# Optimization experiments

Hardware: AMD Instinct MI355X
Metric: run time of the kernel (lower is better)

## Reference

```python
"""Two-layer hybrid decoder trunk in the parallel head-group (Hymba-style) pattern.

16 learned meta tokens are prepended to x (BATCH, SEQ, D_MODEL); every layer then does
  x = x + RMSNorm_post( W_out [ mLSTM_heads(u) ; MLA_heads(u) ] ),  u = RMSNorm_pre(x)
  x = x + RMSNorm_post( SwiGLU( RMSNorm_pre(x) ) )
where [mLSTM ; MLA] both read columns of ONE combined input projection u @ w_in.
The meta positions are dropped at the end: output (BATCH, SEQ, D_MODEL).
"""
import jax, jax.numpy as jnp
from jax import lax

D_MODEL = 4096
BATCH = 1
SEQ = 16384
DEPTH = 2

N_META = 16
MIX_W = D_MODEL
M_HEADS = 4
M_W = MIX_W // 2
M_V = M_W // M_HEADS
M_QK = M_V // 2
M_CHUNK = 64
CONV_W = 4
A_HEADS = 16
A_W = MIX_W - M_W
A_V = A_W // A_HEADS
NOPE = 128
ROPE = 64
Q_LORA = 1536
KV_LORA = 512
Q_BLOCK = 128
ROPE_THETA = 10000.0
NORM_EPS = 1e-6
D_FF = -(-8 * D_MODEL // (3 * 256)) * 256
IN_SIZES = (M_HEADS * M_QK, M_HEADS * M_QK, M_W, M_W, M_HEADS, M_HEADS, Q_LORA, KV_LORA, ROPE)
N_IN = sum(IN_SIZES)
NEG_SCORE = -1e30


def rmsnorm(x, g):
    xf = x.astype(jnp.float32)
    y = xf * lax.rsqrt(jnp.mean(xf * xf, axis=-1, keepdims=True) + NORM_EPS)
    return (y * g.astype(jnp.float32)).astype(x.dtype)


def split_cols(z):
    idx, acc = [], 0
    for s in IN_SIZES[:-1]:
        acc += s
        idx.append(acc)
    return jnp.split(z, idx, axis=-1)


def apply_rope(x, cos, sin):
    half = x.shape[-1] // 2
    x1 = x[..., :half].astype(jnp.float32)
    x2 = x[..., half:].astype(jnp.float32)
    return jnp.concatenate([x1 * cos - x2 * sin, x1 * sin + x2 * cos], axis=-1).astype(x.dtype)


def causal_dwconv(x, w):
    k_w, c = w.shape
    return lax.conv_general_dilated(x, w[:, None, :].astype(x.dtype), window_strides=(1,),
                                    padding=((k_w - 1, 0),), dimension_numbers=('NWC', 'WIO', 'NWC'),
                                    feature_group_count=c)


def mlstm_chunkwise(q, k, v, log_i, log_f):
    B, H, Lp, dk = q.shape
    dv = v.shape[-1]
    nc = Lp // M_CHUNK

    def chunks(t):
        return jnp.moveaxis(t.reshape(B, H, nc, M_CHUNK, *t.shape[3:]), 2, 0)

    tril = jnp.tril(jnp.ones((M_CHUNK, M_CHUNK), dtype=bool))

    def step(carry, xs):
        C, n, m = carry
        qc, kc, vc, li, lf = xs
        qf = qc.astype(jnp.float32)
        kf = kc.astype(jnp.float32)
        vf = vc.astype(jnp.float32)
        b = jnp.cumsum(lf, axis=-1)
        g = b[..., -1]
        d = jnp.where(tril, b[..., :, None] - b[..., None, :] + li[..., None, :], -jnp.inf)
        inter = b + m[..., None]
        m_t = jnp.maximum(inter, jnp.max(d, axis=-1))
        w_inter = jnp.exp(inter - m_t)
        s = jnp.einsum('bhtd,bhsd->bhts', qf, kf) * jnp.exp(d - m_t[..., None])
        num = w_inter[..., None] * jnp.einsum('bhtd,bhde->bhte', qf, C) + jnp.einsum('bhts,bhse->bhte', s, vf)
        den = w_inter * jnp.einsum('bhtd,bhd->bht', qf, n) + jnp.sum(s, axis=-1)
        h = num / jnp.maximum(jnp.abs(den), jnp.exp(-m_t))[..., None]
        a = g[..., None] - b + li
        m_new = jnp.maximum(g + m, jnp.max(a, axis=-1))
        decay = jnp.exp(g + m - m_new)
        wk = kf * jnp.exp(a - m_new[..., None])[..., None]
        C_new = decay[..., None, None] * C + jnp.einsum('bhsd,bhse->bhde', wk, vf)
        n_new = decay[..., None] * n + jnp.sum(wk, axis=2)
        return (C_new, n_new, m_new), h

    init = (jnp.zeros((B, H, dk, dv), jnp.float32), jnp.zeros((B, H, dk), jnp.float32),
            jnp.zeros((B, H), jnp.float32))
    xs = (chunks(q), chunks(k), chunks(v), chunks(log_i), chunks(log_f))
    _, h = lax.scan(step, init, xs)
    return jnp.moveaxis(h, 0, 2).reshape(B, H, Lp, dv)


def mlstm_group(q_in, k_in, v_in, o_pre, i_pre, f_pre, conv_w, b_gates, g_mnorm):
    B, L, _ = v_in.shape
    qk = jax.nn.silu(causal_dwconv(jnp.concatenate([q_in, k_in], axis=-1), conv_w))
    q, k = jnp.split(qk, 2, axis=-1)
    pad = (-L) % M_CHUNK

    def heads(t, dim):
        t = t.reshape(B, L, M_HEADS, dim).transpose(0, 2, 1, 3)
        return jnp.pad(t, ((0, 0), (0, 0), (pad, 0), (0, 0)))

    def gate_pad(t, fill):
        return jnp.pad(jnp.transpose(t, (0, 2, 1)), ((0, 0), (0, 0), (pad, 0)), constant_values=fill)

    log_i = gate_pad(i_pre.astype(jnp.float32) + b_gates[:M_HEADS].astype(jnp.float32), -jnp.inf)
    log_f = gate_pad(jax.nn.log_sigmoid(f_pre.astype(jnp.float32) + b_gates[M_HEADS:].astype(jnp.float32)), 0.0)
    h = mlstm_chunkwise(heads(q, M_QK) * (M_QK ** -0.5), heads(k, M_QK), heads(v_in, M_V), log_i, log_f)
    h = h[:, :, pad:].transpose(0, 2, 1, 3)
    h = rmsnorm(h, g_mnorm.reshape(M_HEADS, M_V))
    return (jax.nn.sigmoid(o_pre.astype(jnp.float32)) * h.reshape(B, L, M_W)).astype(v_in.dtype)


def mla_group(c_q, c_kv, k_rope, g_cq, w_uq, g_ckv, w_ukv, cos, sin):
    B, L, _ = c_q.shape
    q = (rmsnorm(c_q, g_cq) @ w_uq).reshape(B, L, A_HEADS, NOPE + ROPE)
    q = jnp.concatenate([q[..., :NOPE], apply_rope(q[..., NOPE:], cos[:, None, :], sin[:, None, :])], axis=-1)
    kv = (rmsnorm(c_kv, g_ckv) @ w_ukv).reshape(B, L, A_HEADS, NOPE + A_V)
    kr = apply_rope(k_rope, cos, sin)
    k = jnp.concatenate([kv[..., :NOPE], jnp.broadcast_to(kr[:, :, None, :], (B, L, A_HEADS, ROPE))], axis=-1)
    v = kv[..., NOPE:]
    pad = (-L) % Q_BLOCK
    Lp = L + pad
    nb = Lp // Q_BLOCK

    def prep(t):
        return jnp.pad(t, ((0, 0), (pad, 0), (0, 0), (0, 0))).transpose(0, 2, 1, 3)

    q, k, v = prep(q), prep(k), prep(v)
    q_blocks = jnp.moveaxis(q.reshape(B, A_HEADS, nb, Q_BLOCK, NOPE + ROPE), 2, 0)
    key_pos = jnp.arange(Lp)
    key_ok = key_pos >= pad
    scale = (NOPE + ROPE) ** -0.5

    def attend(args):
        qb, start = args
        s = jnp.einsum('bhqd,bhkd->bhqk', qb, k, preferred_element_type=jnp.float32) * scale
        q_pos = start + jnp.arange(Q_BLOCK)
        mask = (key_pos[None, :] <= q_pos[:, None]) & key_ok[None, :]
        p = jax.nn.softmax(jnp.where(mask, s, NEG_SCORE), axis=-1)
        return jnp.einsum('bhqk,bhkd->bhqd', p.astype(v.dtype), v)

    o = lax.map(attend, (q_blocks, jnp.arange(nb) * Q_BLOCK))
    o = jnp.moveaxis(o, 0, 2).reshape(B, A_HEADS, Lp, A_V)[:, :, pad:]
    return o.transpose(0, 2, 1, 3).reshape(B, L, A_W)


def hybrid_layer(x, cos, sin, g_mix_pre, w_in, conv_w, b_gates, g_mnorm, g_cq, w_uq, g_ckv, w_ukv,
                 w_out, g_mix_post, g_ffn_pre, w_gu, w_down, g_ffn_post):
    u = rmsnorm(x, g_mix_pre)
    mq, mk, mv, mo, mi, mf, cq, ckv, kr = split_cols(u @ w_in)
    h_m = mlstm_group(mq, mk, mv, mo, mi, mf, conv_w, b_gates, g_mnorm)
    h_a = mla_group(cq, ckv, kr, g_cq, w_uq, g_ckv, w_ukv, cos, sin)
    mix = jnp.concatenate([h_m, h_a.astype(h_m.dtype)], axis=-1) @ w_out
    x = x + rmsnorm(mix, g_mix_post)
    gate, up = jnp.split(rmsnorm(x, g_ffn_pre) @ w_gu, 2, axis=-1)
    y = (jax.nn.silu(gate) * up) @ w_down
    return x + rmsnorm(y, g_ffn_post)


def setup_inputs(seed: int = 0) -> dict:
    key = jax.random.key(seed)
    ks = jax.random.split(key, 20)
    f32 = jnp.float32

    def nrm(k, shape, scale):
        return jax.random.normal(k, shape, f32) * scale

    def gain(k, shape):
        return 1.0 + 0.05 * jax.random.normal(k, shape, f32)

    f_bias = jnp.linspace(3.0, 6.0, M_HEADS, dtype=f32)[None, :] + 0.1 * jax.random.normal(ks[8], (DEPTH, M_HEADS), f32)
    i_bias = 0.1 * jax.random.normal(ks[9], (DEPTH, M_HEADS), f32)
    return {
        'x': nrm(ks[0], (BATCH, SEQ, D_MODEL), 1.0),
        'meta': nrm(ks[1], (N_META, D_MODEL), 1.0),
        'g_mix_pre': gain(ks[2], (DEPTH, D_MODEL)),
        'w_in': nrm(ks[3], (DEPTH, D_MODEL, N_IN), D_MODEL ** -0.5),
        'conv_w': nrm(ks[4], (DEPTH, CONV_W, 2 * M_HEADS * M_QK), CONV_W ** -0.5),
        'b_gates': jnp.concatenate([i_bias, f_bias], axis=-1),
        'g_mnorm': gain(ks[5], (DEPTH, M_W)),
        'g_cq': gain(ks[6], (DEPTH, Q_LORA)),
        'w_uq': nrm(ks[7], (DEPTH, Q_LORA, A_HEADS * (NOPE + ROPE)), Q_LORA ** -0.5),
        'g_ckv': gain(ks[10], (DEPTH, KV_LORA)),
        'w_ukv': nrm(ks[11], (DEPTH, KV_LORA, A_HEADS * (NOPE + A_V)), KV_LORA ** -0.5),
        'w_out': nrm(ks[12], (DEPTH, MIX_W, D_MODEL), MIX_W ** -0.5),
        'g_mix_post': gain(ks[13], (DEPTH, D_MODEL)),
        'g_ffn_pre': gain(ks[14], (DEPTH, D_MODEL)),
        'w_gu': nrm(ks[15], (DEPTH, D_MODEL, 2 * D_FF), D_MODEL ** -0.5),
        'w_down': nrm(ks[16], (DEPTH, D_FF, D_MODEL), D_FF ** -0.5),
        'g_ffn_post': gain(ks[17], (DEPTH, D_MODEL)),
    }


def reference(x, meta, g_mix_pre, w_in, conv_w, b_gates, g_mnorm, g_cq, w_uq, g_ckv, w_ukv,
              w_out, g_mix_post, g_ffn_pre, w_gu, w_down, g_ffn_post):
    B = x.shape[0]
    h = jnp.concatenate([jnp.broadcast_to(meta[None].astype(x.dtype), (B, N_META, D_MODEL)), x], axis=1)
    L = h.shape[1]
    pos = jnp.arange(L, dtype=jnp.float32)
    inv_freq = ROPE_THETA ** (-jnp.arange(ROPE // 2, dtype=jnp.float32) / (ROPE // 2))
    ang = pos[:, None] * inv_freq[None, :]
    cos, sin = jnp.cos(ang), jnp.sin(ang)
    for l in range(DEPTH):
        h = hybrid_layer(h, cos, sin, g_mix_pre[l], w_in[l], conv_w[l], b_gates[l], g_mnorm[l], g_cq[l],
                         w_uq[l], g_ckv[l], w_ukv[l], w_out[l], g_mix_post[l], g_ffn_pre[l], w_gu[l],
                         w_down[l], g_ffn_post[l])
    return h[:, N_META:]
```

## Files before the change

kernel.hip:

```cpp
#include <hip/hip_runtime.h>
#include <cstdio>
#include <cstdint>

#ifndef MK_PER_PHASE
#define MK_PER_PHASE 0
#endif

#define LAS __attribute__((address_space(3)))
typedef unsigned short bf16_t;
typedef short bf16x8 __attribute__((ext_vector_type(8)));
typedef short s16x4 __attribute__((ext_vector_type(4)));
typedef float f32x4 __attribute__((ext_vector_type(4)));
typedef float f32x16 __attribute__((ext_vector_type(16)));
typedef unsigned u32x4 __attribute__((ext_vector_type(4)));
typedef unsigned u32x2 __attribute__((ext_vector_type(2)));

constexpr int DM = 4096, SEQ = 16384, NMETA = 16;
constexpr int RFIRST = 240;
constexpr int R = 16640;
constexpr int NIN = 8448;
constexpr int ZQ = 0, ZK = 1024, ZV = 2048, ZO = 4096, ZCQ = 6144, ZCKV = 7680, ZKR = 8192, ZGI = 8256, ZGF = 8260;
constexpr int NIN_SRC = 8264;
constexpr int QL = 1536, KVL = 512, NQF = 3072, NKVF = 4096;
constexpr int DFF = 11008, NGU = 22016;
constexpr float EPS = 1e-6f;
constexpr int NCHUNK = R / 64;
constexpr int NQB = R / 256;

constexpr size_t MiB = 1u << 20;
constexpr size_t WS_CTL = 0, CTL_BYTES = 1 * MiB;
constexpr size_t WS_COS = 2 * MiB, WS_SIN = 5 * MiB;
constexpr size_t WS_LI = 8 * MiB, WS_LF = 9 * MiB;
constexpr size_t SZ_WIN = (size_t)NIN * DM * 2, SZ_WUQ = (size_t)NQF * QL * 2, SZ_WUKV = (size_t)NKVF * KVL * 2,
                 SZ_WOUT = (size_t)DM * DM * 2, SZ_WGU = (size_t)NGU * DM * 2, SZ_WDN = (size_t)DM * DFF * 2;
constexpr size_t SZ_WL = SZ_WIN + SZ_WUQ + SZ_WUKV + SZ_WOUT + SZ_WGU + SZ_WDN;
constexpr size_t WS_W = 16 * MiB;
constexpr size_t WS_HRES = WS_W + 2 * SZ_WL;
constexpr size_t WS_U = WS_HRES + (size_t)R * DM * 4;
constexpr size_t WS_Z = WS_U + (size_t)R * DM * 2;
constexpr size_t WS_QC = WS_Z + (size_t)R * NIN * 2;
constexpr size_t WS_KC = WS_QC + (size_t)R * 1024 * 2;
constexpr size_t WS_CQN = WS_KC + (size_t)R * 1024 * 2;
constexpr size_t WS_CKVN = WS_CQN + (size_t)R * QL * 2;
constexpr size_t WS_KRR = WS_CKVN + (size_t)R * KVL * 2;
constexpr size_t WS_QF = WS_KRR + (size_t)R * 64 * 2;
constexpr size_t WS_KVF = WS_QF + (size_t)R * NQF * 2;
constexpr size_t WS_HM = WS_KVF + (size_t)R * NKVF * 2;
constexpr size_t WS_HCAT = WS_HM + (size_t)R * 2048 * 4;
constexpr size_t WS_END = WS_HCAT + (size_t)R * DM * 2;
static_assert((size_t)R * DFF * 2 <= WS_CKVN - WS_Z, "act overlay fits in z|qc|kc|cqn");
constexpr int CW_BAR = 4096;
constexpr int CW_Q = 16384;

__device__ __forceinline__ float bf2f(unsigned short b) { return __uint_as_float(((unsigned)b) << 16); }
__device__ __forceinline__ float bflo(unsigned w) { return __uint_as_float(w << 16); }
__device__ __forceinline__ float bfhi(unsigned w) { return __uint_as_float(w & 0xffff0000u); }
__device__ __forceinline__ unsigned cvt_pk_bf16(float lo, float hi) { unsigned r; asm volatile("v_cvt_pk_bf16_f32 %0, %1, %2" : "=v"(r) : "v"(lo), "v"(hi)); return r; }
__device__ __forceinline__ unsigned short f2bf(float f) { return (unsigned short)(cvt_pk_bf16(f, 0.f) & 0xffffu); }
__device__ __forceinline__ float wave_sum(float v) {
#pragma unroll
    for (int o = 1; o < 64; o <<= 1) v += __shfl_xor(v, o);
    return v;
}
__device__ __forceinline__ float fexp(float x) { return __builtin_amdgcn_exp2f(x * 1.4426950408889634f); }
__device__ __forceinline__ int opaque(int x) { asm volatile("" : "+v"(x)); return x; }
#define LDS_WAIT() asm volatile("s_waitcnt lgkmcnt(0)" ::: "memory")
#define SBAR() __builtin_amdgcn_sched_barrier(0)

#define XB_TMO      128
#define XB_XCNT(j)  (256  + 64 * (j))
#define XB_XSUB(j)  (1280 + 64 * (j))
#define XB_XGEN(j)  (2304 + 64 * (j))
#define XB_TOP      3328
#define XB_TOPGEN   3392
#define XCD_BAR_WORDS 3456
#define XB_SPIN_CAP (1u << 20)

__device__ __forceinline__ unsigned xb_ld(unsigned* p)              { return __hip_atomic_load(p, __ATOMIC_RELAXED, __HIP_MEMORY_SCOPE_AGENT); }
__device__ __forceinline__ unsigned xb_add(unsigned* p, unsigned v) { return __hip_atomic_fetch_add(p, v, __ATOMIC_RELAXED, __HIP_MEMORY_SCOPE_AGENT); }
__device__ __forceinline__ unsigned xb_xcc_id() { return (unsigned)__builtin_amdgcn_s_getreg((3 << 11) | 20) & 0xFu; }
#define XB_SPIN(cond, bar) do { unsigned _sp = 0; while (cond) { __builtin_amdgcn_s_sleep(1); \
    if ((++_sp & 255u) == 0u) { if (xb_ld(&(bar)[XB_TMO])) break; if (_sp > XB_SPIN_CAP) { atomicAdd(&(bar)[XB_TMO], 1u); break; } } } } while (0)

struct XcdBarrier { unsigned* bar; unsigned x; volatile LAS unsigned* st; };

__device__ __forceinline__ XcdBarrier xcd_barrier_post(unsigned* bar, volatile LAS unsigned* st) {
    XcdBarrier b; b.bar = bar; b.x = xb_xcc_id(); b.st = st;
    if (threadIdx.x == 0) (void)xb_add(&bar[XB_XCNT(b.x)], 1u);
    return b;
}
__device__ __forceinline__ void xcd_barrier_complete(unsigned* bar, unsigned x, unsigned& nloc, unsigned& nx) {
    const unsigned G = gridDim.x * gridDim.y * gridDim.z;
    unsigned sum, cnt, mine, sp = 0u;
    for (;;) {
        sum = 0u; cnt = 0u; mine = 0u;
#pragma unroll
        for (unsigned j = 0; j < 16; ++j) { const unsigned c = xb_ld(&bar[XB_XCNT(j)]); sum += c; cnt += (c > 0u) ? 1u : 0u; mine = (j == x) ? c : mine; }
        if (sum == G) break;
        __builtin_amdgcn_s_sleep(1);
        if ((++sp & 255u) == 0u) { if (xb_ld(&bar[XB_TMO])) break; if (sp > XB_SPIN_CAP) { atomicAdd(&bar[XB_TMO], 1u); break; } }
    }
    nloc = mine > 0u ? mine : 1u; nx = cnt > 0u ? cnt : 1u;
}
__device__ __forceinline__ void xcd_barrier(const XcdBarrier& b) {
    asm volatile("s_waitcnt vmcnt(0)" ::: "memory");
// ... 460 lines not shown
    const int NT = 4 * qb + 1;
    float m_reg = -1e30f, l_reg = 0; f32x16 o[4] = {};
    const int krow = tid >> 3, kc8 = tid & 7;
    const int kwr = krow * 384 + ((kc8 ^ ((krow >> 1) & 7)) << 4);
    const int sr = tid >> 4, sc = (tid & 15) * 8;
    const int vst0 = v_st(sr, sc), vst1 = v_st(32 + sr, sc);
    const unsigned vb0 = (unsigned)(uintptr_t)V_lds + (unsigned)v_rd_base(lane);
    bf16x8 sk[3], sv[2];
#define LOADT(t) do { const int kb_ = (3 + (t)) * KVBLK; const bf16_t* kp_ = kvf + (size_t)(kb_ + krow) * NKVF + head * 256 + kc8 * 8; \
        sk[0] = *(const bf16x8*)kp_; sk[1] = *(const bf16x8*)(kp_ + 64); sk[2] = *(const bf16x8*)(krr + (size_t)(kb_ + krow) * 64 + kc8 * 8); \
        sv[0] = *(const bf16x8*)(kvf + (size_t)(kb_ + sr) * NKVF + head * 256 + 128 + sc); sv[1] = *(const bf16x8*)(kvf + (size_t)(kb_ + 32 + sr) * NKVF + head * 256 + 128 + sc); } while (0)
#define WRITET(bf) do { _Pragma("unroll") for (int i = 0; i < 3; ++i) *(LAS bf16x8*)(K_lds + (bf) * SHM_K + kwr + 128 * i) = sk[i]; \
        *(LAS bf16x8*)(V_lds + (bf) * SHM_V + vst0) = sv[0]; *(LAS bf16x8*)(V_lds + (bf) * SHM_V + vst1) = sv[1]; } while (0)
#define RESC(a) do { if (__any((a) < 1.f)) { if (hi == 0) al_l[r32] = (a); asm volatile("s_waitcnt lgkmcnt(0)" ::: "memory");              \
                     _Pragma("unroll") for (int d_ = 0; d_ < 4; ++d_) _Pragma("unroll") for (int r = 0; r < 16; ++r) o[d_][r] *= al_l[crow(r, hi)]; } } while (0)
#define STEP(t, BUF) do { \
        if ((t) + 1 < NT) LOADT((t) + 1); \
        f32x16 p0, p1; float mn, alpha; bf16x8 pa0, pa1, pa2, pa3; \
        qkt<BUF>(p0, p1, K_lds, r32, hi, qr); \
        { const int kb_ = (3 + (t)) * KVBLK; \
          if (kb_ + KVBLK - 1 > row_w0 || kb_ < RFIRST) { const float NEG = -__builtin_inff(); \
            _Pragma("unroll") for (int r = 0; r < 16; ++r) { const int key0 = kb_ + crow(r, hi); \
                if (key0 > qrow || key0 < RFIRST) p0[r] = NEG; if (key0 + 32 > qrow || key0 + 32 < RFIRST) p1[r] = NEG; } } } \
        partialSM(p0, p1, m_reg, mn, alpha); \
        RESC(alpha); \
        finishSM(p0, p1, alpha, l_reg, pa0, pa1, pa2, pa3); SBAR(); \
        pv_tile<BUF>(o, vb0, pa0, pa1, pa2, pa3); \
        if ((t) + 1 < NT) WRITET((BUF) ^ 1); \
        __syncthreads(); } while (0)
    LOADT(0); WRITET(0); __syncthreads();
    for (int t = 0; t < NT; t += 2) {
        STEP(t, 0);
        if (t + 1 < NT) STEP(t + 1, 1);
    }
    if (hi == 0) li_l[r32] = l_reg; asm volatile("s_waitcnt lgkmcnt(0)" ::: "memory");
    float rli[16];
#pragma unroll
    for (int r = 0; r < 16; ++r) rli[r] = __builtin_amdgcn_rcpf(li_l[crow(r, hi)]);
    bf16_t* Ow = hcat + (size_t)row_w0 * DM + 2048 + head * 128;
#pragma unroll
    for (int r = 0; r < 16; ++r) { const int orow = crow(r, hi);
#pragma unroll
        for (int d0 = 0; d0 < 4; ++d0) { const float v = o[d0][r] * rli[r]; const float vn = __shfl_xor(v, 1);
            if ((r32 & 1) == 0 && row_w0 + orow >= RFIRST) *(unsigned*)(Ow + (size_t)orow * DM + d0 * 32 + r32) = cvt_pk_bf16(v, vn); } }
#undef LOADT
#undef WRITET
#undef RESC
#undef STEP
}
}

namespace mls {
constexpr int QP = 528, VP = 272, SP = 144;
constexpr int Q_OFF = 0, K_OFF = 33792, V_OFF = 67584, S_OFF = 84992, SC_OFF = 94208, DEN_OFF = 110592, N_OFF = 110848;
__device__ __forceinline__ f32x4 mfma16(bf16x8 a, bf16x8 b, f32x4 c) { return __builtin_amdgcn_mfma_f32_16x16x32_bf16(a, b, c, 0, 0, 0); }
#define TR64(dst, addr, off) asm volatile("ds_read_b64_tr_b16 %0, %1 offset:%2" : "=&v"(dst) : "v"(addr), "i"(off) : "memory")

__device__ __forceinline__ void mlstm_unit(LAS unsigned char* lds, int h, int sl, const bf16_t* qc, const bf16_t* kc, const bf16_t* z, const float* li, const float* lf, float* hm) {
    const int tid = opaque(threadIdx.x), wave = __builtin_amdgcn_readfirstlane(tid >> 6), lane = tid & 63, n16 = lane & 15, g = lane >> 4;
    const int tq = (lane >> 2) & 3, tp = lane & 3;
    const unsigned lbase = (unsigned)(uintptr_t)lds;
    LAS float* sc_u = (LAS float*)(lds + SC_OFF + wave * 2048); LAS float* sc_vv = sc_u + 64; LAS float* sc_wi = sc_u + 128; LAS float* sc_fl = sc_u + 192; LAS float* sc_ew = sc_u + 256;
    LAS float* den_l = (LAS float*)(lds + DEN_OFF); LAS float* nbuf = (LAS float*)(lds + N_OFF);
    const int dvb = sl * 128 + wave * 16;
    f32x4 Cacc[16];
#pragma unroll
    for (int i = 0; i < 16; ++i) Cacc[i] = (f32x4){0.f, 0.f, 0.f, 0.f};
    float m_c = 0.f;
    nbuf[tid] = 0.f;
    bf16x8 sq[4], sk[4], sv[2];
    const int srow = tid >> 5, sch = tid & 31, vrow0 = tid >> 4, vch = tid & 15;
    const bf16_t* gq = qc + (size_t)srow * 1024 + h * 256 + sch * 8; const bf16_t* gk = kc + (size_t)srow * 1024 + h * 256 + sch * 8;
    const bf16_t* gv = z + (size_t)vrow0 * NIN + ZV + h * 512 + sl * 128 + vch * 8;
    LAS unsigned char* wq = lds + Q_OFF + srow * QP + sch * 16; LAS unsigned char* wv = lds + V_OFF + vrow0 * VP + vch * 16;
#define ML_LOAD(c) do { const size_t r0_ = (size_t)(c) * 64; \
        _Pragma("unroll") for (int i = 0; i < 4; ++i) { sq[i] = *(const bf16x8*)(gq + (r0_ + 16 * i) * 1024); sk[i] = *(const bf16x8*)(gk + (r0_ + 16 * i) * 1024); } \
        sv[0] = *(const bf16x8*)(gv + r0_ * NIN); sv[1] = *(const bf16x8*)(gv + (r0_ + 32) * NIN); } while (0)
#define ML_WRITE() do { _Pragma("unroll") for (int i = 0; i < 4; ++i) { *(LAS bf16x8*)(wq + i * 16 * QP) = sq[i]; *(LAS bf16x8*)(wq + (K_OFF - Q_OFF) + i * 16 * QP) = sk[i]; } \
        *(LAS bf16x8*)(wv) = sv[0]; *(LAS bf16x8*)(wv + 32 * VP) = sv[1]; } while (0)
    LAS const unsigned char* qrow_b = lds + Q_OFF + n16 * QP + g * 16;
    LAS const unsigned char* qsub_b = lds + Q_OFF + n16 * QP + (g >> 1) * 16 + (g & 1) * 8;
    LAS const unsigned char* srow_b = lds + S_OFF + n16 * SP + g * 16;
    const unsigned ktr_b = lbase + K_OFF + (8 * g + tq) * QP + (tp >> 1) * 16 + (tp & 1) * 8;
    const unsigned vtr_b = lbase + V_OFF + (8 * g + tq) * VP + (2 * wave + (tp >> 1)) * 16 + (tp & 1) * 8;
    ML_LOAD(3); ML_WRITE(); __syncthreads();
    for (int c = 3; c < NCHUNK; ++c) {
        if (c + 1 < NCHUNK) ML_LOAD(c + 1);
        const size_t r0 = (size_t)c * 64;
        const float li_t = li[(r0 + lane) * 4 + h], lf_t = lf[(r0 + lane) * 4 + h];
        float b = lf_t;
#pragma unroll
        for (int o = 1; o < 64; o <<= 1) { const float t_ = __shfl_up(b, o); if (lane >= o) b += t_; }
        const float vv = li_t - b;
        float pm = vv;
#pragma unroll
        for (int o = 1; o < 64; o <<= 1) { const float t_ = __shfl_up(pm, o); if (lane >= o) pm = fmaxf(pm, t_); }
        const float gl = __shfl(b, 63), vvmax = __shfl(pm, 63);
        const float mt_ = fmaxf(b + m_c, b + pm);
        const float u_t = b - mt_;
        const float m_next = fmaxf(gl + m_c, gl + vvmax);
        const float decay = fexp(gl + m_c - m_next);
        sc_u[lane] = u_t; sc_vv[lane] = vv; sc_wi[lane] = fexp(u_t + m_c); sc_fl[lane] = fexp(-mt_); sc_ew[lane] = fexp(gl + vv - m_next);
        LDS_WAIT();
        {
            const int tT = wave >> 1, sT0 = 2 * (wave & 1);
            f32x4 s0 = (f32x4){0.f, 0.f, 0.f, 0.f}, s1 = s0;
            if (sT0 <= tT) {
                LAS const unsigned char* ab = qrow_b + tT * 16 * QP; LAS const unsigned char* bb = qrow_b + (K_OFF - Q_OFF) + sT0 * 16 * QP;
#pragma unroll
                for (int ks = 0; ks < 8; ++ks) {
                    const bf16x8 a = *(const LAS bf16x8*)(ab + ks * 64);
                    const bf16x8 b0 = *(const LAS bf16x8*)(bb + ks * 64);
                    const bf16x8 b1 = *(const LAS bf16x8*)(bb + 16 * QP + ks * 64);
                    s0 = mfma16(a, b0, s0); s1 = mfma16(a, b1, s1);
                    if ((ks & 3) == 3) SBAR();
                }
            }
#pragma unroll
            for (int jj = 0; jj < 2; ++jj) {
                const int s_ = 16 * (sT0 + jj) + n16; const float vvs = sc_vv[s_];
#pragma unroll
                for (int i = 0; i < 4; ++i) { const int t_ = 16 * tT + 4 * g + i;
                    const float sv_ = (jj == 0 ? s0[i] : s1[i]);
                    const float val = (s_ <= t_) ? sv_ * fexp(sc_u[t_] + vvs) : 0.f;
                    *(LAS unsigned short*)(lds + S_OFF + t_ * SP + s_ * 2) = f2bf(val); }
            }
        }
        f32x4 acc[4];
#pragma unroll
        for (int mt = 0; mt < 4; ++mt) acc[mt] = (f32x4){0.f, 0.f, 0.f, 0.f};
#pragma unroll
        for (int i = 0; i < 8; ++i) {
            u32x4 bw; bw.x = cvt_pk_bf16(Cacc[2 * i][0], Cacc[2 * i][1]); bw.y = cvt_pk_bf16(Cacc[2 * i][2], Cacc[2 * i][3]);
            bw.z = cvt_pk_bf16(Cacc[2 * i + 1][0], Cacc[2 * i + 1][1]); bw.w = cvt_pk_bf16(Cacc[2 * i + 1][2], Cacc[2 * i + 1][3]);
            const bf16x8 bfr = *reinterpret_cast<bf16x8*>(&bw);
#pragma unroll
            for (int mt = 0; mt < 4; ++mt) {
                const u32x2 lo = *(const LAS u32x2*)(qsub_b + mt * 16 * QP + i * 64);
                const u32x2 hi2 = *(const LAS u32x2*)(qsub_b + mt * 16 * QP + i * 64 + 32);
                u32x4 aw = (u32x4){lo.x, lo.y, hi2.x, hi2.y};
                acc[mt] = mfma16(*reinterpret_cast<bf16x8*>(&aw), bfr, acc[mt]); }
            if (i & 1) SBAR();
        }
#pragma unroll
        for (int mt = 0; mt < 4; ++mt)
#pragma unroll
            for (int i = 0; i < 4; ++i) acc[mt][i] *= sc_wi[16 * mt + 4 * g + i];
        __syncthreads();
        LAS const float* ncur = nbuf + (c & 1) * 256; LAS float* nnext = nbuf + ((c + 1) & 1) * 256;
        {
            const int t_ = 8 * wave + (lane >> 3), seg = lane & 7;
            float sv8[8]; unpack8(*(const LAS u32x4*)(lds + S_OFF + t_ * SP + seg * 16), sv8);
            float rsum = ((sv8[0] + sv8[1]) + (sv8[2] + sv8[3])) + ((sv8[4] + sv8[5]) + (sv8[6] + sv8[7]));
            float qn = 0.f;
#pragma unroll
            for (int cc = 0; cc < 4; ++cc) { float q8[8]; unpack8(*(const LAS u32x4*)(lds + Q_OFF + t_ * QP + (4 * seg + cc) * 16), q8);
                const f32x4 n0 = *(const LAS f32x4*)(ncur + 32 * seg + 8 * cc), n1 = *(const LAS f32x4*)(ncur + 32 * seg + 8 * cc + 4);
                qn += (q8[0] * n0[0] + q8[1] * n0[1]) + (q8[2] * n0[2] + q8[3] * n0[3]) + (q8[4] * n1[0] + q8[5] * n1[1]) + (q8[6] * n1[2] + q8[7] * n1[3]); }
            rsum += __shfl_xor(rsum, 1); rsum += __shfl_xor(rsum, 2); rsum += __shfl_xor(rsum, 4);
            qn += __shfl_xor(qn, 1); qn += __shfl_xor(qn, 2); qn += __shfl_xor(qn, 4);
            if (seg == 0) den_l[t_] = sc_wi[t_] * qn + rsum;
        }
        if (tid < 256) { float nn = decay * ncur[tid]; LAS const unsigned char* kp = lds + K_OFF + tid * 2;
#pragma unroll 8
            for (int s_ = 0; s_ < 64; ++s_) nn += sc_ew[s_] * bf2f(*(const LAS unsigned short*)(kp + s_ * QP));
            nnext[tid] = nn; }
        bf16x8 vB[2];
        { s16x4 l0, h0, l1, h1;
          TR64(l0, vtr_b, 0); TR64(h0, vtr_b, 4 * VP); TR64(l1, vtr_b, 32 * VP); TR64(h1, vtr_b, 36 * VP); LDS_WAIT(); SBAR();
          vB[0] = (bf16x8){l0[0], l0[1], l0[2], l0[3], h0[0], h0[1], h0[2], h0[3]}; vB[1] = (bf16x8){l1[0], l1[1], l1[2], l1[3], h1[0], h1[1], h1[2], h1[3]}; }
#pragma unroll
        for (int ks = 0; ks < 2; ++ks)
#pragma unroll
            for (int mt = 0; mt < 4; ++mt) {
                const bf16x8 a = *(const LAS bf16x8*)(srow_b + mt * 16 * SP + ks * 64);
                acc[mt] = mfma16(a, vB[ks], acc[mt]); }
        __syncthreads();
        { float* hp = hm + (r0 + 4 * g) * 2048 + h * 512 + dvb + n16;
#pragma unroll
          for (int mt = 0; mt < 4; ++mt)
#pragma unroll
            for (int i = 0; i < 4; ++i) { const int t_ = 16 * mt + 4 * g + i; const float d = fmaxf(fabsf(den_l[t_]), sc_fl[t_]);
                hp[(size_t)(16 * mt + i) * 2048] = acc[mt][i] / d; } }
        bf16x8 vBs[2];
#pragma unroll
        for (int ks = 0; ks < 2; ++ks) { float f8[8]; unpack8(*reinterpret_cast<u32x4*>(&vB[ks]), f8);
#pragma unroll
            for (int j = 0; j < 8; ++j) f8[j] *= sc_ew[32 * ks + 8 * g + j];
            u32x4 w = pack8f(f8); vBs[ks] = *reinterpret_cast<bf16x8*>(&w); }
#pragma unroll
        for (int i = 0; i < 16; ++i) Cacc[i] *= decay;
#define ML_UPD(ks, ib) do { s16x4 l0, h0, l1, h1, l2, h2, l3, h3; constexpr int o_ = (ks) * 32 * QP + (ib) * 32; \
            TR64(l0, ktr_b, o_); TR64(h0, ktr_b, o_ + 4 * QP); TR64(l1, ktr_b, o_ + 32); TR64(h1, ktr_b, o_ + 32 + 4 * QP); \
            TR64(l2, ktr_b, o_ + 64); TR64(h2, ktr_b, o_ + 64 + 4 * QP); TR64(l3, ktr_b, o_ + 96); TR64(h3, ktr_b, o_ + 96 + 4 * QP); LDS_WAIT(); SBAR(); \
            Cacc[(ib) + 0] = mfma16((bf16x8){l0[0], l0[1], l0[2], l0[3], h0[0], h0[1], h0[2], h0[3]}, vBs[ks], Cacc[(ib) + 0]); \
            Cacc[(ib) + 1] = mfma16((bf16x8){l1[0], l1[1], l1[2], l1[3], h1[0], h1[1], h1[2], h1[3]}, vBs[ks], Cacc[(ib) + 1]); \
            Cacc[(ib) + 2] = mfma16((bf16x8){l2[0], l2[1], l2[2], l2[3], h2[0], h2[1], h2[2], h2[3]}, vBs[ks], Cacc[(ib) + 2]); \
            Cacc[(ib) + 3] = mfma16((bf16x8){l3[0], l3[1], l3[2], l3[3], h3[0], h3[1], h3[2], h3[3]}, vBs[ks], Cacc[(ib) + 3]); } while (0)
        ML_UPD(0, 0); ML_UPD(0, 4); ML_UPD(0, 8); ML_UPD(0, 12); ML_UPD(1, 0); ML_UPD(1, 4); ML_UPD(1, 8); ML_UPD(1, 12);
#undef ML_UPD
        m_c = m_next;
        __syncthreads();
        if (c + 1 < NCHUNK) ML_WRITE();
        __syncthreads();
    }
#undef ML_LOAD
#undef ML_WRITE
}
#undef TR64
}

constexpr int LDS_BYTES = 147456;
constexpr int MISC_OFF = 131072 + 4096;
constexpr int NPHASE = 21;
struct Args { Ptrs p; int ph_lo, ph_hi; };

__global__ void __launch_bounds__(512, 2) fwd_kernel(Args args) {
    extern __shared__ __attribute__((aligned(16))) unsigned char lds_raw[];
    LAS unsigned char* lds = (LAS unsigned char*)lds_raw;
    volatile LAS unsigned* MISC = (volatile LAS unsigned*)(lds + MISC_OFF);
    const int tid = threadIdx.x, lane = tid & 63, wave = __builtin_amdgcn_readfirstlane(tid >> 6);
    const int G = gridDim.x; const int bx = blockIdx.x;
    const int gw = bx * 8 + wave, NGW = G * 8;
    const Ptrs& P = args.p;
    unsigned char* ws = P.ws;
    unsigned* ctl = (unsigned*)(ws + WS_CTL);
    if (tid < 64) MISC[tid] = 0u;
    __syncthreads();
#if MK_PER_PHASE
    XcdBarrier bar; bar.bar = ctl + CW_BAR; bar.x = 0; bar.st = nullptr;
#define GRID_BAR() do { } while (0)
#else
    XcdBarrier bar = xcd_barrier_post(ctl + CW_BAR, MISC + 8);
#define GRID_BAR() xcd_barrier(bar)
#endif
    const int lo = args.ph_lo, hi = args.ph_hi;
#ifndef PH_MASK
#define PH_MASK 0xFFFF
#endif
#define PHON(t) (((PH_MASK) >> (t)) & 1)
#define IN(k) (lo <= (k) && (k) < hi)
#define BOTH(k) (IN(k) && IN((k) + 1))

    float* hres = (float*)(ws + WS_HRES); bf16_t* u = (bf16_t*)(ws + WS_U); bf16_t* z = (bf16_t*)(ws + WS_Z);
    bf16_t* qc = (bf16_t*)(ws + WS_QC); bf16_t* kc = (bf16_t*)(ws + WS_KC); bf16_t* cqn = (bf16_t*)(ws + WS_CQN); bf16_t* ckvn = (bf16_t*)(ws + WS_CKVN);
    bf16_t* krr = (bf16_t*)(ws + WS_KRR); bf16_t* qf = (bf16_t*)(ws + WS_QF); bf16_t* kvf = (bf16_t*)(ws + WS_KVF); float* hm = (float*)(ws + WS_HM);
    bf16_t* hcat = (bf16_t*)(ws + WS_HCAT); bf16_t* mix = z; bf16_t* act = z; bf16_t* yb = kvf;
    float* cosT = (float*)(ws + WS_COS); float* sinT = (float*)(ws + WS_SIN); float* li = (float*)(ws + WS_LI); float* lf = (float*)(ws + WS_LF);

    if (PHON(0) && IN(0)) { p_prologue(P, lds, gw, NGW, wave, lane); if (BOTH(0)) GRID_BAR(); }

#pragma unroll 1
    for (int l = 0; l < 2; ++l) {
        const int pb = 1 + 10 * l;
        if (PHON(1) && IN(pb + 0)) {
            pg8::Gemm g{u, w_ptr(ws, l, 0), R, NIN, DM, DM, DM}; pg8::StaticOrder S; S.init(R, NIN, G, bx);
            pg8::EpiBf16 E{z, NIN};
            pg8::gemm_phase<pg8::EpiBf16>(lds, g, S, E);
            if (BOTH(pb + 0)) GRID_BAR();
        }
        if (PHON(2) && IN(pb + 1)) {
            p_prep(z, P.in[4] + (size_t)l * 4 * 2048, P.in[5] + l * 8, P.in[7] + (size_t)l * QL, P.in[9] + (size_t)l * KVL, cosT, sinT, qc, kc, li, lf, cqn, ckvn, krr, gw, NGW, lane);
            if (BOTH(pb + 1)) GRID_BAR();
        }
        if (PHON(3) && IN(pb + 2)) {
#pragma unroll 1
            for (int gi = 0; gi < 2; ++gi) {
                pg8::Gemm g{gi ? ckvn : cqn, w_ptr(ws, l, gi ? 2 : 1), R, gi ? NKVF : NQF, gi ? KVL : QL, gi ? KVL : QL, gi ? KVL : QL};
                pg8::StaticOrder S; S.init(R, g.N, G, bx);
                pg8::EpiBf16 E{gi ? kvf : qf, g.N}; pg8::gemm_phase<pg8::EpiBf16>(lds, g, S, E);
                __syncthreads();
            }
            if (BOTH(pb + 2)) GRID_BAR();
        }
        if (PHON(4) && IN(pb + 3)) {
            unsigned* qhead = ctl + CW_Q + 64 * l;
            constexpr int NUNITS = 16 + NQB * 16;
            for (;;) {
                __syncthreads();
                if (tid == 0) MISC[0] = __hip_atomic_fetch_add(qhead, 1u, __ATOMIC_RELAXED, __HIP_MEMORY_SCOPE_AGENT);
                __syncthreads();
                const int un = (int)MISC[0];
                if (un >= NUNITS) break;
                if (un < 16) { if (!PHON(16)) mls::mlstm_unit(lds, un >> 2, un & 3, qc, kc, z, li, lf, hm); }
                else if (!PHON(17)) { const int i = un - 16; att::attn_unit((LAS char*)lds, i & 15, (NQB - 1) - (i >> 4), qf, kvf, krr, cosT, sinT, hcat); }
            }
            if (BOTH(pb + 3)) GRID_BAR();
        }
        if (PHON(5) && IN(pb + 4)) {
            p_hcat(hm, z, P.in[6] + (size_t)l * 2048, hcat, gw, NGW, lane);
            if (BOTH(pb + 4)) GRID_BAR();
        }
        if (PHON(6) && IN(pb + 5)) {
            pg8::Gemm g{hcat, w_ptr(ws, l, 3), R, DM, DM, DM, DM}; pg8::StaticOrder S; S.init(R, DM, G, bx);
            pg8::EpiBf16 E{mix, DM}; pg8::gemm_phase<pg8::EpiBf16>(lds, g, S, E);
            if (BOTH(pb + 5)) GRID_BAR();
        }
        if (PHON(7) && IN(pb + 6)) {
            p_resnorm(mix, hres, P.in[12] + (size_t)l * DM, P.in[13] + (size_t)l * DM, u, nullptr, gw, NGW, lane);
            if (BOTH(pb + 6)) GRID_BAR();
        }
        if (PHON(8) && IN(pb + 7)) {
            pg8::Gemm g{u, w_ptr(ws, l, 4), R, NGU, DM, DM, DM}; pg8::StaticOrder S; S.init(R, NGU, G, bx);
            pg8::EpiSwiGLU E{act, DFF}; pg8::gemm_phase<pg8::EpiSwiGLU>(lds, g, S, E);
            if (BOTH(pb + 7)) GRID_BAR();
        }
        if (PHON(9) && IN(pb + 8)) {
            pg8::Gemm g{act, w_ptr(ws, l, 5), R, DM, DFF, DFF, DFF}; pg8::StaticOrder S; S.init(R, DM, G, bx);
            pg8::EpiBf16 E{yb, DM}; pg8::gemm_phase<pg8::EpiBf16>(lds, g, S, E);
            if (BOTH(pb + 8)) GRID_BAR();
        }
        if (PHON(10) && IN(pb + 9)) {
            if (l == 0) p_resnorm(yb, hres, P.in[16], P.in[2] + DM, u, nullptr, gw, NGW, lane);
            else p_resnorm(yb, hres, P.in[16] + DM, nullptr, nullptr, P.out, gw, NGW, lane);
            if (BOTH(pb + 9)) GRID_BAR();
        }
    }
#undef IN
#undef BOTH
}

extern "C" void kernel_launch(void* const* d_in, const int* in_sizes, int n_in, void* d_out, int out_size, void* d_ws, size_t ws_size, hipStream_t stream) {
    static int grid = 0;
    if (grid == 0) {
        if (n_in != 17 || out_size != SEQ * DM || ws_size < WS_END) { fprintf(stderr, "kernel_launch: unexpected shapes (n_in %d, out %d, ws %zu < %zu)\n", n_in, out_size, ws_size, (size_t)WS_END); grid = -1; return; }
        int dev = 0, cus = 0, per_cu = 0;
        if (hipGetDevice(&dev) != hipSuccess || hipDeviceGetAttribute(&cus, hipDeviceAttributeMultiprocessorCount, dev) != hipSuccess) { grid = -1; return; }
        if (hipFuncSetAttribute((const void*)fwd_kernel, hipFuncAttributeMaxDynamicSharedMemorySize, LDS_BYTES) != hipSuccess) { fprintf(stderr, "kernel_launch: hipFuncSetAttribute failed\n"); grid = -1; return; }
        if (hipOccupancyMaxActiveBlocksPerMultiprocessor(&per_cu, (const void*)fwd_kernel, 512, LDS_BYTES) != hipSuccess || per_cu < 1) fprintf(stderr, "kernel_launch: occupancy query reports %d\n", per_cu);
        (void)hipGetLastError();
        grid = cus;
    }
    if (grid < 0) return;
    (void)hipMemsetAsync((char*)d_ws + WS_CTL, 0, CTL_BYTES, stream);
    Args a{};
    for (int i = 0; i < 17; ++i) a.p.in[i] = (const float*)d_in[i];
    a.p.out = (float*)d_out; a.p.ws = (unsigned char*)d_ws;
#if MK_PER_PHASE
    for (int ph = 0; ph < NPHASE; ++ph) { a.ph_lo = ph; a.ph_hi = ph + 1; hipLaunchKernelGGL(fwd_kernel, dim3(grid), dim3(512), LDS_BYTES, stream, a); }
#else
    a.ph_lo = 0; a.ph_hi = NPHASE;
    hipLaunchKernelGGL(fwd_kernel, dim3(grid), dim3(512), LDS_BYTES, stream, a);
#endif
}
```

Baseline: 18.59 ms.

## Split mLSTM recurrence into sequence groups with state-only pre-pass and combine

The mLSTM chunk recurrence, previously one serial unit per head and slice (16 units over all chunks), is split into four sequence groups. State-only units compute each group's end C/n states into workspace, and output units for later groups wait on a counter, then combine prior group states with decay coefficients derived from a gate prefix scan. This shortens the serial critical path of the mixer phase at the cost of 48 extra state units, extra global state traffic and a spin-wait. It also precomputes reciprocal denominators, prefetches gate values, drops some scheduling barriers, and adds a DUP_MASK phase-repeat timing hook that is off by default.

```diff
diff --git a/kernel.hip b/kernel.hip
--- a/kernel.hip
+++ b/kernel.hip
@@ -47,10 +47,13 @@
 constexpr size_t WS_KVF = WS_QF + (size_t)R * NQF * 2;
 constexpr size_t WS_HM = WS_KVF + (size_t)R * NKVF * 2;
 constexpr size_t WS_HCAT = WS_HM + (size_t)R * 2048 * 4;
-constexpr size_t WS_END = WS_HCAT + (size_t)R * DM * 2;
+constexpr size_t WS_CST = WS_HCAT + (size_t)R * DM * 2;
+constexpr size_t WS_NST = WS_CST + (size_t)3 * 16 * 512 * 64 * 4;
+constexpr size_t WS_END = WS_NST + (size_t)3 * 16 * 256 * 4;
 static_assert((size_t)R * DFF * 2 <= WS_CKVN - WS_Z, "act overlay fits in z|qc|kc|cqn");
 constexpr int CW_BAR = 4096;
 constexpr int CW_Q = 16384;
+constexpr int CW_P1 = 32768;
 
 __device__ __forceinline__ float bf2f(unsigned short b) { return __uint_as_float(((unsigned)b) << 16); }
 __device__ __forceinline__ float bflo(unsigned w) { return __uint_as_float(w << 16); }
@@ -617,11 +620,11 @@
 
 namespace mls {
 constexpr int QP = 528, VP = 272, SP = 144;
-constexpr int Q_OFF = 0, K_OFF = 33792, V_OFF = 67584, S_OFF = 84992, SC_OFF = 94208, DEN_OFF = 110592, N_OFF = 110848;
+constexpr int Q_OFF = 0, K_OFF = 33792, V_OFF = 67584, S_OFF = 84992, SC_OFF = 94208, DEN_OFF = 110592, N_OFF = 110848, GC_OFF = 112896;
 __device__ __forceinline__ f32x4 mfma16(bf16x8 a, bf16x8 b, f32x4 c) { return __builtin_amdgcn_mfma_f32_16x16x32_bf16(a, b, c, 0, 0, 0); }
 #define TR64(dst, addr, off) asm volatile("ds_read_b64_tr_b16 %0, %1 offset:%2" : "=&v"(dst) : "v"(addr), "i"(off) : "memory")
 
-__device__ __forceinline__ void mlstm_unit(LAS unsigned char* lds, int h, int sl, const bf16_t* qc, const bf16_t* kc, const bf16_t* z, const float* li, const float* lf, float* hm) {
+__device__ __forceinline__ void mlstm_unit(LAS unsigned char* lds, int h, int sl, int grp, int so, const bf16_t* qc, const bf16_t* kc, const bf16_t* z, const float* li, const float* lf, float* hm, float* cst, float* nst, unsigned* p1cnt, unsigned* tmo) {
     const int tid = opaque(threadIdx.x), wave = __builtin_amdgcn_readfirstlane(tid >> 6), lane = tid & 63, n16 = lane & 15, g = lane >> 4;
     const int tq = (lane >> 2) & 3, tp = lane & 3;
     const unsigned lbase = (unsigned)(uintptr_t)lds;
@@ -633,14 +636,40 @@
     for (int i = 0; i < 16; ++i) Cacc[i] = (f32x4){0.f, 0.f, 0.f, 0.f};
     float m_c = 0.f;
     nbuf[tid] = 0.f;
-    bf16x8 sq[4], sk[4], sv[2];
+    const int u16 = h * 4 + sl;
+    const int c_beg = grp == 0 ? 3 : (grp == 1 ? 67 : (grp == 2 ? 131 : 195)), c_end = grp == 0 ? 67 : (grp == 1 ? 131 : (grp == 2 ? 195 : NCHUNK));
+    float coef0 = 0.f, coef1 = 0.f, coef2 = 0.f;
+    if (grp > 0) {
+        LAS float* gC = (LAS float*)(lds + GC_OFF); LAS float* vmC = gC + 264;
+        for (int c = 3 + wave; c < c_beg; c += 8) {
+            const float li_t = li[((size_t)c * 64 + lane) * 4 + h], lf_t = lf[((size_t)c * 64 + lane) * 4 + h];
+            float b = lf_t;
+#pragma unroll
+            for (int o = 1; o < 64; o <<= 1) { const float t_ = __shfl_up(b, o); if (lane >= o) b += t_; }
+            float vm = li_t - b;
+#pragma unroll
+            for (int o = 1; o < 64; o <<= 1) vm = fmaxf(vm, __shfl_xor(vm, o));
+            if (lane == 63) { gC[c] = b; vmC[c] = vm; }
+        }
+        __syncthreads();
+        float m = 0.f, mS1 = 0.f, mS2 = 0.f, mS3 = 0.f, G1 = 0.f, G2 = 0.f;
+        for (int c = 3; c < c_beg; ++c) { const float gg = gC[c]; m = fmaxf(gg + m, gg + vmC[c]);
+            if (c >= 67 && c < 131) G1 += gg; if (c >= 131 && c < 195) G2 += gg;
+            if (c == 66) mS1 = m; if (c == 130) mS2 = m; if (c == 194) mS3 = m; }
+        m_c = m;
+        const float P1 = fexp(G1 + mS1 - mS2), P2 = fexp(G2 + mS2 - mS3);
+        if (grp == 1) { coef0 = 1.f; }
+        else if (grp == 2) { coef0 = P1; coef1 = 1.f; }
+        else { coef0 = P2 * P1; coef1 = P2; coef2 = 1.f; }
+    }
+    bf16x8 sq[4], sk[4], sv[2]; float pli, plf;
     const int srow = tid >> 5, sch = tid & 31, vrow0 = tid >> 4, vch = tid & 15;
     const bf16_t* gq = qc + (size_t)srow * 1024 + h * 256 + sch * 8; const bf16_t* gk = kc + (size_t)srow * 1024 + h * 256 + sch * 8;
     const bf16_t* gv = z + (size_t)vrow0 * NIN + ZV + h * 512 + sl * 128 + vch * 8;
     LAS unsigned char* wq = lds + Q_OFF + srow * QP + sch * 16; LAS unsigned char* wv = lds + V_OFF + vrow0 * VP + vch * 16;
 #define ML_LOAD(c) do { const size_t r0_ = (size_t)(c) * 64; \
         _Pragma("unroll") for (int i = 0; i < 4; ++i) { sq[i] = *(const bf16x8*)(gq + (r0_ + 16 * i) * 1024); sk[i] = *(const bf16x8*)(gk + (r0_ + 16 * i) * 1024); } \
-        sv[0] = *(const bf16x8*)(gv + r0_ * NIN); sv[1] = *(const bf16x8*)(gv + (r0_ + 32) * NIN); } while (0)
+        sv[0] = *(const bf16x8*)(gv + r0_ * NIN); sv[1] = *(const bf16x8*)(gv + (r0_ + 32) * NIN); pli = li[(r0_ + lane) * 4 + h]; plf = lf[(r0_ + lane) * 4 + h]; } while (0)
 #define ML_WRITE() do { _Pragma("unroll") for (int i = 0; i < 4; ++i) { *(LAS bf16x8*)(wq + i * 16 * QP) = sq[i]; *(LAS bf16x8*)(wq + (K_OFF - Q_OFF) + i * 16 * QP) = sk[i]; } \
         *(LAS bf16x8*)(wv) = sv[0]; *(LAS bf16x8*)(wv + 32 * VP) = sv[1]; } while (0)
     LAS const unsigned char* qrow_b = lds + Q_OFF + n16 * QP + g * 16;
@@ -648,11 +677,27 @@
     LAS const unsigned char* srow_b = lds + S_OFF + n16 * SP + g * 16;
     const unsigned ktr_b = lbase + K_OFF + (8 * g + tq) * QP + (tp >> 1) * 16 + (tp & 1) * 8;
     const unsigned vtr_b = lbase + V_OFF + (8 * g + tq) * VP + (2 * wave + (tp >> 1)) * 16 + (tp & 1) * 8;
-    ML_LOAD(3); ML_WRITE(); __syncthreads();
-    for (int c = 3; c < NCHUNK; ++c) {
-        if (c + 1 < NCHUNK) ML_LOAD(c + 1);
+    if (!so && grp > 0) {
+        if (tid == 0) { unsigned sp = 0;
+            while (__hip_atomic_load(p1cnt, __ATOMIC_RELAXED, __HIP_MEMORY_SCOPE_AGENT) < 48u) { __builtin_amdgcn_s_sleep(8);
+                if ((++sp & 255u) == 0u) { if (__hip_atomic_load(tmo, __ATOMIC_RELAXED, __HIP_MEMORY_SCOPE_AGENT)) break; if (sp > (1u << 22)) { atomicAdd(tmo, 1u); break; } } }
+            __builtin_amdgcn_fence(__ATOMIC_ACQUIRE, "agent");
+            asm volatile("s_waitcnt vmcnt(0)" ::: "memory"); }
+        __syncthreads();
+        float nacc = 0.f;
+#pragma unroll
+        for (int gp = 0; gp < 3; ++gp) { const float cf = gp == 0 ? coef0 : (gp == 1 ? coef1 : coef2);
+            if (gp < grp) { const f32x4* src = (const f32x4*)(cst + (((size_t)gp * 16 + u16) * 512 + tid) * 64);
+#pragma unroll
+                for (int i = 0; i < 16; ++i) Cacc[i] += cf * src[i];
+                if (tid < 256) nacc += cf * nst[((size_t)gp * 16 + u16) * 256 + tid]; } }
+        if (tid < 256) nbuf[(c_beg & 1) * 256 + tid] = nacc;
+    }
+    ML_LOAD(c_beg); ML_WRITE(); __syncthreads();
+    for (int c = c_beg; c < c_end; ++c) {
+        const float li_t = pli, lf_t = plf;
+        if (c + 1 < c_end) ML_LOAD(c + 1);
         const size_t r0 = (size_t)c * 64;
-        const float li_t = li[(r0 + lane) * 4 + h], lf_t = lf[(r0 + lane) * 4 + h];
         float b = lf_t;
 #pragma unroll
         for (int o = 1; o < 64; o <<= 1) { const float t_ = __shfl_up(b, o); if (lane >= o) b += t_; }
@@ -667,6 +712,8 @@
         const float decay = fexp(gl + m_c - m_next);
         sc_u[lane] = u_t; sc_vv[lane] = vv; sc_wi[lane] = fexp(u_t + m_c); sc_fl[lane] = fexp(-mt_); sc_ew[lane] = fexp(gl + vv - m_next);
         LDS_WAIT();
+        f32x4 acc[4];
+        if (!so) {
         {
             const int tT = wave >> 1, sT0 = 2 * (wave & 1);
             f32x4 s0 = (f32x4){0.f, 0.f, 0.f, 0.f}, s1 = s0;
@@ -678,7 +725,6 @@
                     const bf16x8 b0 = *(const LAS bf16x8*)(bb + ks * 64);
                     const bf16x8 b1 = *(const LAS bf16x8*)(bb + 16 * QP + ks * 64);
                     s0 = mfma16(a, b0, s0); s1 = mfma16(a, b1, s1);
-                    if ((ks & 3) == 3) SBAR();
                 }
             }
 #pragma unroll
@@ -691,7 +737,6 @@
                     *(LAS unsigned short*)(lds + S_OFF + t_ * SP + s_ * 2) = f2bf(val); }
             }
         }
-        f32x4 acc[4];
 #pragma unroll
         for (int mt = 0; mt < 4; ++mt) acc[mt] = (f32x4){0.f, 0.f, 0.f, 0.f};
 #pragma unroll
@@ -705,15 +750,15 @@
                 const u32x2 hi2 = *(const LAS u32x2*)(qsub_b + mt * 16 * QP + i * 64 + 32);
                 u32x4 aw = (u32x4){lo.x, lo.y, hi2.x, hi2.y};
                 acc[mt] = mfma16(*reinterpret_cast<bf16x8*>(&aw), bfr, acc[mt]); }
-            if (i & 1) SBAR();
         }
 #pragma unroll
         for (int mt = 0; mt < 4; ++mt)
 #pragma unroll
             for (int i = 0; i < 4; ++i) acc[mt][i] *= sc_wi[16 * mt + 4 * g + i];
         __syncthreads();
+        }
         LAS const float* ncur = nbuf + (c & 1) * 256; LAS float* nnext = nbuf + ((c + 1) & 1) * 256;
-        {
+        if (!so) {
             const int t_ = 8 * wave + (lane >> 3), seg = lane & 7;
             float sv8[8]; unpack8(*(const LAS u32x4*)(lds + S_OFF + t_ * SP + seg * 16), sv8);
             float rsum = ((sv8[0] + sv8[1]) + (sv8[2] + sv8[3])) + ((sv8[4] + sv8[5]) + (sv8[6] + sv8[7]));
@@ -724,7 +769,7 @@
                 qn += (q8[0] * n0[0] + q8[1] * n0[1]) + (q8[2] * n0[2] + q8[3] * n0[3]) + (q8[4] * n1[0] + q8[5] * n1[1]) + (q8[6] * n1[2] + q8[7] * n1[3]); }
             rsum += __shfl_xor(rsum, 1); rsum += __shfl_xor(rsum, 2); rsum += __shfl_xor(rsum, 4);
             qn += __shfl_xor(qn, 1); qn += __shfl_xor(qn, 2); qn += __shfl_xor(qn, 4);
-            if (seg == 0) den_l[t_] = sc_wi[t_] * qn + rsum;
+            if (seg == 0) den_l[t_] = 1.0f / fmaxf(fabsf(sc_wi[t_] * qn + rsum), sc_fl[t_]);
         }
         if (tid < 256) { float nn = decay * ncur[tid]; LAS const unsigned char* kp = lds + K_OFF + tid * 2;
 #pragma unroll 8
@@ -734,6 +779,7 @@
         { s16x4 l0, h0, l1, h1;
           TR64(l0, vtr_b, 0); TR64(h0, vtr_b, 4 * VP); TR64(l1, vtr_b, 32 * VP); TR64(h1, vtr_b, 36 * VP); LDS_WAIT(); SBAR();
           vB[0] = (bf16x8){l0[0], l0[1], l0[2], l0[3], h0[0], h0[1], h0[2], h0[3]}; vB[1] = (bf16x8){l1[0], l1[1], l1[2], l1[3], h1[0], h1[1], h1[2], h1[3]}; }
+        if (!so) {
 #pragma unroll
         for (int ks = 0; ks < 2; ++ks)
 #pragma unroll
@@ -745,8 +791,9 @@
 #pragma unroll
           for (int mt = 0; mt < 4; ++mt)
 #pragma unroll
-            for (int i = 0; i < 4; ++i) { const int t_ = 16 * mt + 4 * g + i; const float d = fmaxf(fabsf(den_l[t_]), sc_fl[t_]);
-                hp[(size_t)(16 * mt + i) * 2048] = acc[mt][i] / d; } }
+            for (int i = 0; i < 4; ++i) { const int t_ = 16 * mt + 4 * g + i;
+                hp[(size_t)(16 * mt + i) * 2048] = acc[mt][i] * den_l[t_]; } }
+        }
         bf16x8 vBs[2];
 #pragma unroll
         for (int ks = 0; ks < 2; ++ks) { float f8[8]; unpack8(*reinterpret_cast<u32x4*>(&vB[ks]), f8);
@@ -766,8 +813,18 @@
 #undef ML_UPD
         m_c = m_next;
         __syncthreads();
-        if (c + 1 < NCHUNK) ML_WRITE();
+        if (c + 1 < c_end) ML_WRITE();
         __syncthreads();
+    }
+    if (so) {
+        f32x4* dst = (f32x4*)(cst + (((size_t)grp * 16 + u16) * 512 + tid) * 64);
+#pragma unroll
+        for (int i = 0; i < 16; ++i) dst[i] = Cacc[i];
+        if (tid < 256) nst[((size_t)grp * 16 + u16) * 256 + tid] = nbuf[(c_end & 1) * 256 + tid];
+        asm volatile("s_waitcnt vmcnt(0)" ::: "memory");
+        __syncthreads();
+        if (tid == 0) { __builtin_amdgcn_fence(__ATOMIC_RELEASE, "agent"); asm volatile("s_waitcnt vmcnt(0)" ::: "memory");
+            __hip_atomic_fetch_add(p1cnt, 1u, __ATOMIC_RELAXED, __HIP_MEMORY_SCOPE_AGENT); }
     }
 #undef ML_LOAD
 #undef ML_WRITE
@@ -804,6 +861,10 @@
 #define PH_MASK 0xFFFF
 #endif
 #define PHON(t) (((PH_MASK) >> (t)) & 1)
+#ifndef DUP_MASK
+#define DUP_MASK 0
+#endif
+#define NREP(t) ((((DUP_MASK) >> (t)) & 1) ? 2 : 1)
 #define IN(k) (lo <= (k) && (k) < hi)
 #define BOTH(k) (IN(k) && IN((k) + 1))
 
@@ -813,22 +874,22 @@
     bf16_t* hcat = (bf16_t*)(ws + WS_HCAT); bf16_t* mix = z; bf16_t* act = z; bf16_t* yb = kvf;
     float* cosT = (float*)(ws + WS_COS); float* sinT = (float*)(ws + WS_SIN); float* li = (float*)(ws + WS_LI); float* lf = (float*)(ws + WS_LF);
 
-    if (PHON(0) && IN(0)) { p_prologue(P, lds, gw, NGW, wave, lane); if (BOTH(0)) GRID_BAR(); }
+    if (PHON(0) && IN(0)) { for (int rep = 0; rep < NREP(0); ++rep) { p_prologue(P, lds, gw, NGW, wave, lane); if (BOTH(0)) GRID_BAR(); } }
 
 #pragma unroll 1
     for (int l = 0; l < 2; ++l) {
         const int pb = 1 + 10 * l;
-        if (PHON(1) && IN(pb + 0)) {
+        if (PHON(1) && IN(pb + 0)) { for (int rep = 0; rep < NREP(1); ++rep) {
             pg8::Gemm g{u, w_ptr(ws, l, 0), R, NIN, DM, DM, DM}; pg8::StaticOrder S; S.init(R, NIN, G, bx);
             pg8::EpiBf16 E{z, NIN};
             pg8::gemm_phase<pg8::EpiBf16>(lds, g, S, E);
             if (BOTH(pb + 0)) GRID_BAR();
-        }
-        if (PHON(2) && IN(pb + 1)) {
+        } }
+        if (PHON(2) && IN(pb + 1)) { for (int rep = 0; rep < NREP(2); ++rep) {
             p_prep(z, P.in[4] + (size_t)l * 4 * 2048, P.in[5] + l * 8, P.in[7] + (size_t)l * QL, P.in[9] + (size_t)l * KVL, cosT, sinT, qc, kc, li, lf, cqn, ckvn, krr, gw, NGW, lane);
             if (BOTH(pb + 1)) GRID_BAR();
-        }
-        if (PHON(3) && IN(pb + 2)) {
+        } }
+        if (PHON(3) && IN(pb + 2)) { for (int rep = 0; rep < NREP(3); ++rep) {
 #pragma unroll 1
             for (int gi = 0; gi < 2; ++gi) {
                 pg8::Gemm g{gi ? ckvn : cqn, w_ptr(ws, l, gi ? 2 : 1), R, gi ? NKVF : NQF, gi ? KVL : QL, gi ? KVL : QL, gi ? KVL : QL};
@@ -837,44 +898,46 @@
                 __syncthreads();
             }
             if (BOTH(pb + 2)) GRID_BAR();
-        }
-        if (PHON(4) && IN(pb + 3)) {
-            unsigned* qhead = ctl + CW_Q + 64 * l;
-            constexpr int NUNITS = 16 + NQB * 16;
+        } }
+        if (PHON(4) && IN(pb + 3)) { for (int rep = 0; rep < NREP(4); ++rep) {
+            unsigned* qhead = ctl + CW_Q + 64 * l + 1024 * rep;
+            constexpr int NUNITS = 48 + 64 + NQB * 16;
+            unsigned* p1cnt = ctl + CW_P1 + 64 * l + 1024 * rep; float* cst = (float*)(ws + WS_CST); float* nst = (float*)(ws + WS_NST);
             for (;;) {
                 __syncthreads();
                 if (tid == 0) MISC[0] = __hip_atomic_fetch_add(qhead, 1u, __ATOMIC_RELAXED, __HIP_MEMORY_SCOPE_AGENT);
                 __syncthreads();
                 const int un = (int)MISC[0];
                 if (un >= NUNITS) break;
-                if (un < 16) { if (!PHON(16)) mls::mlstm_unit(lds, un >> 2, un & 3, qc, kc, z, li, lf, hm); }
-                else if (!PHON(17)) { const int i = un - 16; att::attn_unit((LAS char*)lds, i & 15, (NQB - 1) - (i >> 4), qf, kvf, krr, cosT, sinT, hcat); }
+                if (un < 112) { if (!PHON(16) && !(rep == 1 && PHON(18))) { const int so = un < 48, v_ = so ? un : un - 48;
+                    mls::mlstm_unit(lds, (v_ & 15) >> 2, v_ & 3, v_ >> 4, so, qc, kc, z, li, lf, hm, cst, nst, p1cnt, ctl + CW_BAR + XB_TMO); } }
+                else if (!PHON(17) && !(rep == 1 && PHON(19))) { const int i = un - 112; att::attn_unit((LAS char*)lds, i & 15, (NQB - 1) - (i >> 4), qf, kvf, krr, cosT, sinT, hcat); }
             }
             if (BOTH(pb + 3)) GRID_BAR();
-        }
-        if (PHON(5) && IN(pb + 4)) {
+        } }
+        if (PHON(5) && IN(pb + 4)) { for (int rep = 0; rep < NREP(5); ++rep) {
             p_hcat(hm, z, P.in[6] + (size_t)l * 2048, hcat, gw, NGW, lane);
             if (BOTH(pb + 4)) GRID_BAR();
-        }
-        if (PHON(6) && IN(pb + 5)) {
+        } }
+        if (PHON(6) && IN(pb + 5)) { for (int rep = 0; rep < NREP(6); ++rep) {
             pg8::Gemm g{hcat, w_ptr(ws, l, 3), R, DM, DM, DM, DM}; pg8::StaticOrder S; S.init(R, DM, G, bx);
             pg8::EpiBf16 E{mix, DM}; pg8::gemm_phase<pg8::EpiBf16>(lds, g, S, E);
             if (BOTH(pb + 5)) GRID_BAR();
-        }
+        } }
         if (PHON(7) && IN(pb + 6)) {
             p_resnorm(mix, hres, P.in[12] + (size_t)l * DM, P.in[13] + (size_t)l * DM, u, nullptr, gw, NGW, lane);
             if (BOTH(pb + 6)) GRID_BAR();
         }
-        if (PHON(8) && IN(pb + 7)) {
+        if (PHON(8) && IN(pb + 7)) { for (int rep = 0; rep < NREP(8); ++rep) {
             pg8::Gemm g{u, w_ptr(ws, l, 4), R, NGU, DM, DM, DM}; pg8::StaticOrder S; S.init(R, NGU, G, bx);
             pg8::EpiSwiGLU E{act, DFF}; pg8::gemm_phase<pg8::EpiSwiGLU>(lds, g, S, E);
             if (BOTH(pb + 7)) GRID_BAR();
-        }
-        if (PHON(9) && IN(pb + 8)) {
+        } }
+        if (PHON(9) && IN(pb + 8)) { for (int rep = 0; rep < NREP(9); ++rep) {
             pg8::Gemm g{act, w_ptr(ws, l, 5), R, DM, DFF, DFF, DFF}; pg8::StaticOrder S; S.init(R, DM, G, bx);
             pg8::EpiBf16 E{yb, DM}; pg8::gemm_phase<pg8::EpiBf16>(lds, g, S, E);
             if (BOTH(pb + 8)) GRID_BAR();
-        }
+        } }
         if (PHON(10) && IN(pb + 9)) {
             if (l == 0) p_resnorm(yb, hres, P.in[16], P.in[2] + DM, u, nullptr, gw, NGW, lane);
             else p_resnorm(yb, hres, P.in[16] + DM, nullptr, nullptr, P.out, gw, NGW, lane);
```

Result: faster. 15.89 ms (-14.5%).
